# Performance work log

Hardware: AMD Instinct MI355X
Metric: run time of the kernel (lower is better)

## Reference

```python
"""Hybrid parallel-branch decoder trunk (causal), DEPTH layers plus a final RMSNorm.

Each layer:
  h  = RMSNorm(x)
  one combined input projection of h -> [GLA q | k | v | z_a | gate-lowrank | conv B | C | xc | z_c | merge gates]
  branch A: gated linear attention (GLA, chunked), per-head RMSNorm, * silu(z_a), proj to D_MODEL
  branch B: short gated conv  B * causal_dwconv3(C * xc), * silu(z_c), proj to D_MODEL
  merge: sigmoid(g_a) * y_a + sigmoid(g_c) * y_c, then one output projection, residual add
  per-layer embedding: r += sigmoid(RMSNorm(r) W_pg) * (p[i] W_pe)
Inputs:  x (BATCH, SEQ, D_MODEL), p (DEPTH, BATCH, SEQ, 256), per-layer weights stacked on DEPTH.
Output:  (BATCH, SEQ, D_MODEL)
"""
import jax, jax.numpy as jnp
from jax import lax
import numpy as np

D_MODEL = 1024
BATCH = 2
SEQ = 8192
DEPTH = 1

GLA_HEADS = 4
GLA_DK = 128
GLA_DV = 256
GLA_KW = GLA_HEADS * GLA_DK
GLA_VW = GLA_HEADS * GLA_DV
GATE_RANK = 16
GATE_NORMALIZER = 16.0
GLA_CHUNK = 64
CONV_WIDTH = 1024
CONV_K = 3
PLE_DIM = 256
EPS = 1e-6

SPLITS = [GLA_KW, GLA_KW, GLA_VW, GLA_VW, GATE_RANK,
          CONV_WIDTH, CONV_WIDTH, CONV_WIDTH, CONV_WIDTH,
          D_MODEL, D_MODEL]
IN_COLS = sum(SPLITS)


def rms_norm(x, g):
    xf = x.astype(jnp.float32)
    y = xf * lax.rsqrt(jnp.mean(xf * xf, axis=-1, keepdims=True) + EPS)
    return (y * g.astype(jnp.float32)).astype(x.dtype)


def gla_chunked(q, k, v, gk):
    """Causal GLA: S_t = diag(exp(gk_t)) S_{t-1} + k_t^T v_t ; o_t = q_t S_t.
    q, k, gk: (B, S, H, DK); v: (B, S, H, DV). Returns (B, S, H, DV) float32."""
    bsz, s, h, dk = q.shape
    dv = v.shape[-1]
    n = s // GLA_CHUNK

    def to_chunks(t):
        return t.astype(jnp.float32).reshape(bsz, n, GLA_CHUNK, h, t.shape[-1]).transpose(1, 0, 3, 2, 4)

    q, k, v, gk = to_chunks(q) * (dk ** -0.5), to_chunks(k), to_chunks(v), to_chunks(gk)
    b = jnp.cumsum(gk, axis=3)
    b_last = b[:, :, :, -1:, :]
    q_in = q * jnp.exp(b)
    k_in = k * jnp.exp(-b)
    k_dec = k * jnp.exp(b_last - b)
    causal = jnp.tril(jnp.ones((GLA_CHUNK, GLA_CHUNK), dtype=bool))
    a = jnp.where(causal, jnp.einsum('nbhid,nbhjd->nbhij', q_in, k_in), 0.0)
    o_intra = jnp.einsum('nbhij,nbhjv->nbhiv', a, v)
    decay = jnp.exp(b_last[:, :, :, 0, :])

    def step(state, xs):
        q_n, k_n, v_n, d_n = xs
        o_n = jnp.einsum('bhcd,bhdv->bhcv', q_n, state)
        state = d_n[..., None] * state + jnp.einsum('bhcd,bhcv->bhdv', k_n, v_n)
        return state, o_n

    state0 = jnp.zeros((bsz, h, dk, dv), jnp.float32)
    _, o_inter = lax.scan(step, state0, (q_in, k_dec, v, decay))
    o = o_intra + o_inter
    return o.transpose(1, 0, 3, 2, 4).reshape(bsz, s, h, dv)


def causal_dwconv(u, w):
    """u: (B, S, C); w: (K, C). y_t = sum_k w[k] * u_{t-K+1+k}."""
    s = u.shape[1]
    u_pad = jnp.pad(u, ((0, 0), (CONV_K - 1, 0), (0, 0)))
    y = w[0] * u_pad[:, 0:s, :]
    for j in range(1, CONV_K):
        y = y + w[j] * u_pad[:, j:j + s, :]
    return y


def setup_inputs(seed: int = 0) -> dict:
    key = jax.random.key(seed)
    ks = jax.random.split(key, 20)
    nrm = lambda k, shape, scale: jax.random.normal(k, shape, jnp.float32) * scale
    gain = lambda k, shape: 1.0 + 0.05 * jax.random.normal(k, shape, jnp.float32)
    return {
        "x": nrm(ks[0], (BATCH, SEQ, D_MODEL), 1.0),
        "p": nrm(ks[1], (DEPTH, BATCH, SEQ, PLE_DIM), 1.0),
        "norm_mix_g": gain(ks[2], (DEPTH, D_MODEL)),
        "w_in": nrm(ks[3], (DEPTH, D_MODEL, IN_COLS), D_MODEL ** -0.5),
        "b_merge": nrm(ks[4], (DEPTH, 2 * D_MODEL), 0.02),
        "w_gk2": nrm(ks[5], (DEPTH, GATE_RANK, GLA_KW), GATE_RANK ** -0.5),
        "b_gk": nrm(ks[6], (DEPTH, GLA_KW), 0.02),
        "gla_norm_g": gain(ks[7], (DEPTH, GLA_DV)),
        "conv_w": nrm(ks[8], (DEPTH, CONV_K, CONV_WIDTH), CONV_K ** -0.5),
        "w_branch_a": nrm(ks[9], (DEPTH, GLA_VW, D_MODEL), GLA_VW ** -0.5),
        "w_branch_c": nrm(ks[10], (DEPTH, CONV_WIDTH, D_MODEL), CONV_WIDTH ** -0.5),
        "w_out": nrm(ks[11], (DEPTH, D_MODEL, D_MODEL), D_MODEL ** -0.5),
        "norm_ple_g": gain(ks[12], (DEPTH, D_MODEL)),
        "w_ple_gate": nrm(ks[13], (DEPTH, D_MODEL, D_MODEL), D_MODEL ** -0.5),
        "w_ple_proj": nrm(ks[14], (DEPTH, PLE_DIM, D_MODEL), PLE_DIM ** -0.5),
        "norm_final_g": gain(ks[15], (D_MODEL,)),
    }


def reference(x, p, norm_mix_g, w_in, b_merge, w_gk2, b_gk, gla_norm_g, conv_w,
              w_branch_a, w_branch_c, w_out, norm_ple_g, w_ple_gate, w_ple_proj,
              norm_final_g):
    bsz, s, _ = x.shape
    idx = np.cumsum(SPLITS)[:-1].tolist()
    for i in range(DEPTH):
        h = rms_norm(x, norm_mix_g[i])
        proj = jnp.einsum('bsd,dc->bsc', h, w_in[i])
        (q, k, v, z_a, gk_low, cb, cc, xc, z_c, g_a, g_c) = jnp.split(proj, idx, axis=-1)

        gk = jax.nn.log_sigmoid((jnp.einsum('bsr,rk->bsk', gk_low, w_gk2[i]) + b_gk[i]).astype(jnp.float32)) / GATE_NORMALIZER
        o = gla_chunked(q.reshape(bsz, s, GLA_HEADS, GLA_DK),
                        k.reshape(bsz, s, GLA_HEADS, GLA_DK),
                        v.reshape(bsz, s, GLA_HEADS, GLA_DV),
                        gk.reshape(bsz, s, GLA_HEADS, GLA_DK))
        o = rms_norm(o, gla_norm_g[i]).reshape(bsz, s, GLA_VW).astype(x.dtype)
        y_a = jnp.einsum('bsv,vd->bsd', o * jax.nn.silu(z_a), w_branch_a[i])

        u = causal_dwconv(cc * xc, conv_w[i])
        y_c = jnp.einsum('bsc,cd->bsd', (cb * u) * jax.nn.silu(z_c), w_branch_c[i])

        b_ga, b_gc = b_merge[i][:D_MODEL], b_merge[i][D_MODEL:]
        merged = jax.nn.sigmoid(g_a + b_ga) * y_a + jax.nn.sigmoid(g_c + b_gc) * y_c
        x = x + jnp.einsum('bsd,de->bse', merged, w_out[i])

        ple_gate = jax.nn.sigmoid(jnp.einsum('bsd,de->bse', rms_norm(x, norm_ple_g[i]), w_ple_gate[i]))
        x = x + ple_gate * jnp.einsum('bsq,qd->bsd', p[i], w_ple_proj[i])
    return rms_norm(x, norm_final_g)
```

## Files before the change

### kernel.hip

```cpp
#include <hip/hip_runtime.h>
#include <hip/hip_cooperative_groups.h>
#include <cstdio>
#include <cstdint>
namespace cg = cooperative_groups;
namespace pg8 {
#define PG8_LAS __attribute__((address_space(3)))
typedef unsigned short bf16_t;
typedef short bf16x8 __attribute__((ext_vector_type(8)));
typedef float f32x4 __attribute__((ext_vector_type(4)));
typedef unsigned u32x4 __attribute__((ext_vector_type(4)));
constexpr int BM = 256, BK = 64, HALF = 128, HTB = HALF * BK * 2  , STAGE_BYTES = 8 * HTB, NXCD = 8, WGM = 8;

__host__ __device__ __forceinline__ int lds_byte(int r, int c) { const int st = (r >> 4) * 2 + (c >> 5), rr = r & 15, cc = c & 31, ob = rr * 64 + cc * 2; return st * 1024 + (ob ^ (((ob >> 9) & 1) << 5)); }
__host__ __device__ __forceinline__ void stage_rc(int b, int& R, int& C) { const int st = b / 1024, sb = b % 1024, swz = sb ^ (((sb >> 9) & 1) << 5); R = (st >> 1) * 16 + swz / 64; C = (st & 1) * 32 + (swz % 64) / 2; }
__host__ __device__ __forceinline__ int perm32(int rho) { const int n = rho >> 4, i = rho & 15; return 8 * (i >> 2) + 4 * n + (i & 3); }

struct Unit { int pm, pn; };
struct Gemm { const bf16_t* A; const bf16_t* Bt; int M, N, K; };

struct StaticOrder {
    int nM, nN, nwg, G, c;
    __host__ __device__ void init(int M, int N, int G_, int c_) { nM = M / BM; nN = N / BM; nwg = nM * nN; G = G_; c = c_; }
    __host__ __device__ bool next(int i, Unit& u) const {
        const long L = (long)i * G + c; if (L >= nwg) return false;
        int wgid = (int)L; { const int q = nwg / NXCD, r = nwg % NXCD, xcd = wgid % NXCD, off = wgid / NXCD; wgid = (xcd < r ? xcd * (q + 1) : r * (q + 1) + (xcd - r) * q) + off; }
        const int nig = WGM * nN, gid = wgid / nig, fm = gid * WGM, gsz = (nM - fm) < WGM ? (nM - fm) : WGM;
        u.pm = fm + ((wgid % nig) % gsz); u.pn = (wgid % nig) / gsz; return true;
    }
    __device__ __forceinline__ void a_ready(const Unit&) const {}
    __device__ __forceinline__ void done(const Unit&) const {}
};

__device__ __forceinline__ unsigned cvt_pk_bf16(float lo, float hi) { unsigned r; asm volatile("v_cvt_pk_bf16_f32 %0, %1, %2" : "=v"(r) : "v"(lo), "v"(hi)); return r; }
typedef float f32x2 __attribute__((ext_vector_type(2)));
typedef unsigned u32x2 __attribute__((ext_vector_type(2)));
__device__ __forceinline__ float bf_lo(unsigned w) { return __uint_as_float(w << 16); }
__device__ __forceinline__ float bf_hi(unsigned w) { return __uint_as_float(w & 0xffff0000u); }
__device__ __forceinline__ float fsigmoid(float v) { return __builtin_amdgcn_rcpf(1.f + __expf(-v)); }
__device__ __forceinline__ float fsilu(float v) { return v * __builtin_amdgcn_rcpf(1.f + __expf(-v)); }
__device__ __forceinline__ u32x4 pack8(const f32x4 a, const f32x4 b) { u32x4 w; w.x = cvt_pk_bf16(a[0], a[1]); w.y = cvt_pk_bf16(a[2], a[3]); w.z = cvt_pk_bf16(b[0], b[1]); w.w = cvt_pk_bf16(b[2], b[3]); return w; }
__device__ __forceinline__ void unpack8(const u32x4 w, f32x4& a, f32x4& b) { a = (f32x4){bf_lo(w.x), bf_hi(w.x), bf_lo(w.y), bf_hi(w.y)}; b = (f32x4){bf_lo(w.z), bf_hi(w.z), bf_lo(w.w), bf_hi(w.w)}; }
__device__ __forceinline__ f32x4 silu4(f32x4 v) { return (f32x4){fsilu(v[0]), fsilu(v[1]), fsilu(v[2]), fsilu(v[3])}; }
__device__ __forceinline__ f32x4 sigm4(f32x4 v) { return (f32x4){fsigmoid(v[0]), fsigmoid(v[1]), fsigmoid(v[2]), fsigmoid(v[3])}; }

struct EpiIn {
    static constexpr bool PERM = true, AFTER_DRAIN = false, MIDK = false;
    bf16_t *QK, *ACAT, *SZA, *WCX, *R, *SGC; const float* b_merge; int mid_t;
    __device__ __forceinline__ void mid(f32x4 (&)[2][2][4][2], const Unit&, int, int, int, int) const {}
    __device__ __forceinline__ void operator()(const f32x4 (&acc)[2][2][4][2], const Unit& u, int wr, int wc, int fr, int fq) const {
        const int pn = u.pn, row0 = u.pm * BM + wr * 64 + fr, c8 = wc * 32 + 8 * fq;
        __builtin_amdgcn_sched_barrier(0); asm volatile("s_nop 15\n\ts_nop 15\n\ts_nop 15\n\ts_nop 15" ::: "memory"); __builtin_amdgcn_sched_barrier(0);
        if (pn < 12) {
            bf16_t* base; int ldc, colt; const bool act = pn >= 8;
            if (pn < 4) { base = QK; ldc = 1024; colt = pn * 256; } else if (pn < 8) { base = ACAT; ldc = 2048; colt = (pn - 4) * 256; } else { base = SZA; ldc = 1024; colt = (pn - 8) * 256; }
#pragma unroll
            for (int ai = 0; ai < 2; ++ai)
#pragma unroll
                for (int m = 0; m < 4; ++m) { bf16_t* rowp = base + (size_t)(row0 + ai * HALF + m * 16) * ldc + colt + c8;
#pragma unroll
                    for (int bj = 0; bj < 2; ++bj) { f32x4 v0 = acc[ai][bj][m][0], v1 = acc[ai][bj][m][1]; if (act) { v0 = silu4(v0); v1 = silu4(v1); }
                        *(u32x4*)(rowp + bj * HALF) = pack8(v0, v1); } }
        } else if (pn < 28) {
            const bool isw = pn < 20; const int j = isw ? pn - 12 : pn - 20; bf16_t* base = isw ? WCX : ACAT + 1024; const int ldc = isw ? 1024 : 2048;
#pragma unroll
            for (int ai = 0; ai < 2; ++ai)
#pragma unroll
                for (int m = 0; m < 4; ++m) { bf16_t* rowp = base + (size_t)(row0 + ai * HALF + m * 16) * ldc + j * HALF + c8;
                    f32x4 b0 = acc[ai][1][m][0], b1 = acc[ai][1][m][1]; if (!isw) { b0 = silu4(b0); b1 = silu4(b1); }
                    *(u32x4*)rowp = pack8(acc[ai][0][m][0] * b0, acc[ai][0][m][1] * b1); }
        } else {
            const int j = pn - 28, ch = j * HALF + c8;
            const f32x4 ba0 = *(const f32x4*)(b_merge + ch), ba1 = *(const f32x4*)(b_merge + ch + 4), bc0 = *(const f32x4*)(b_merge + 1024 + ch), bc1 = *(const f32x4*)(b_merge + 1024 + ch + 4);
#pragma unroll
            for (int ai = 0; ai < 2; ++ai)
#pragma unroll
                for (int m = 0; m < 4; ++m) { const size_t off = (size_t)(row0 + ai * HALF + m * 16) * 1024 + ch;
                    const f32x4 sa0 = sigm4(acc[ai][0][m][0] + ba0), sa1 = sigm4(acc[ai][0][m][1] + ba1), sc0 = sigm4(acc[ai][1][m][0] + bc0), sc1 = sigm4(acc[ai][1][m][1] + bc1);
                    f32x4 r0, r1;
#pragma unroll
                    for (int e = 0; e < 4; ++e) { r0[e] = sa0[e] * __builtin_amdgcn_rcpf(sc0[e]); r1[e] = sa1[e] * __builtin_amdgcn_rcpf(sc1[e]); }
                    *(u32x4*)(R + off) = pack8(r0, r1); *(u32x4*)(SGC + off) = pack8(sc0, sc1); }
        }
    }
};
struct EpiPlain {
    static constexpr bool PERM = true, AFTER_DRAIN = false, MIDK = false;
    bf16_t* O; int ldc; int mid_t;
// ... 151 lines not shown
            const char* a1 = cA + (size_t)(t + 1) * kstep;
            const char* a2 = last ? nA : cA + (size_t)(t + 2) * kstep; const char* b2 = last ? nB : cB + (size_t)(t + 2) * kstep;
            const char* a3 = a2 + kstep; const char* b3 = b2 + kstep;
            if (last && has_next) S.a_ready(nxt);
            if constexpr (SP2) {
            PG8_LDB(B0, 0, 0); PG8_LDB(B1, 0, 1); PG8_SCHED; PG8_LDA(At, 0, 0); PG8_STAGE(PG8_SA(1, 1), a1 + hstep, voffA);
            PG8_WAIT_V(8); PG8_WAIT_L(0); PG8_BAR; PG8_MMA(0, 0, At, B0); PG8_MMA(0, 1, At, B1); PG8_BAR; PG8_SCHED;
            PG8_LDA(At, 0, 1); PG8_STAGE(PG8_SB(0, 0), b2, voffB); PG8_STAGE(PG8_SB(0, 1), b2 + hstep, voffB); PG8_STAGE(PG8_SA(0, 0), a2, voffA);
            PG8_WAIT_V(8); PG8_WAIT_L(0); PG8_BAR; PG8_MMA(1, 0, At, B0); PG8_MMA(1, 1, At, B1); PG8_BAR; PG8_SCHED;
            PG8_LDB(B0, 1, 0); PG8_LDB(B1, 1, 1); PG8_SCHED; PG8_LDA(At, 1, 0); PG8_STAGE(PG8_SA(0, 1), a2 + hstep, voffA);
            PG8_WAIT_V(8); PG8_WAIT_L(0); PG8_BAR; PG8_MMA(0, 0, At, B0); PG8_MMA(0, 1, At, B1); PG8_BAR; PG8_SCHED;
            PG8_LDA(At, 1, 1); PG8_STAGE(PG8_SB(1, 0), b3, voffB); PG8_STAGE(PG8_SB(1, 1), b3 + hstep, voffB); PG8_STAGE(PG8_SA(1, 0), a3, voffA);
            PG8_WAIT_V(8); PG8_WAIT_L(0); PG8_BAR; PG8_MMA(1, 0, At, B0); PG8_MMA(1, 1, At, B1); PG8_BAR; PG8_SCHED;
            } else {
            PG8_LDB(B0, 0, 0); PG8_SCHED; PG8_LDA(At, 0, 0); PG8_STAGE(PG8_SA(1, 1), a1 + hstep, voffA);
            PG8_WAIT_L(8); PG8_BAR; PG8_WAIT_L(0); PG8_MMA(0, 0, At, B0); PG8_BAR; PG8_SCHED;
            PG8_LDB(B1, 0, 1); PG8_STAGE(PG8_SB(0, 0), b2, voffB);
            PG8_BAR; PG8_WAIT_L(0); PG8_MMA(0, 1, At, B1); PG8_BAR;
            PG8_LDA(At, 0, 1); PG8_STAGE(PG8_SA(0, 0), a2, voffA);
            PG8_BAR; PG8_WAIT_L(0); PG8_MMA(1, 0, At, B0); PG8_BAR; PG8_SCHED;
            PG8_STAGE(PG8_SB(0, 1), b2 + hstep, voffB);
            PG8_WAIT_V(6); PG8_BAR; PG8_MMA(1, 1, At, B1); PG8_BAR;
            PG8_LDB(B0, 1, 0); PG8_SCHED; PG8_LDA(At, 1, 0); PG8_STAGE(PG8_SA(0, 1), a2 + hstep, voffA);
            PG8_WAIT_L(8); PG8_BAR; PG8_WAIT_L(0); PG8_MMA(0, 0, At, B0); PG8_BAR; PG8_SCHED;
            PG8_LDB(B1, 1, 1); PG8_STAGE(PG8_SB(1, 0), b3, voffB);
            PG8_BAR; PG8_WAIT_L(0); PG8_MMA(0, 1, At, B1); PG8_BAR;
            PG8_LDA(At, 1, 1); PG8_STAGE(PG8_SA(1, 0), a3, voffA);
            PG8_BAR; PG8_WAIT_L(0); PG8_MMA(1, 0, At, B0); PG8_BAR; PG8_SCHED;
            PG8_STAGE(PG8_SB(1, 1), b3 + hstep, voffB);
            PG8_WAIT_V(6); PG8_BAR; PG8_MMA(1, 1, At, B1); PG8_BAR;
            }
        }
        if constexpr (ALIGN_EPI) { if (wr == 0) PG8_BAR; }
        if constexpr (!Epi::AFTER_DRAIN) { E(acc, cur, wr, wc, fr, fq); S.done(cur); }
        if (!has_next) break;
#pragma unroll
        for (int a = 0; a < 2; ++a)
#pragma unroll
            for (int b = 0; b < 2; ++b)
#pragma unroll
                for (int m = 0; m < 4; ++m)
#pragma unroll
                    for (int n = 0; n < 2; ++n) acc[a][b][m][n] = (f32x4){0.f, 0.f, 0.f, 0.f};
        cur = nxt; cA = nA; cB = nB; ++ui;
        if constexpr (ALIGN_EPI) { if (wr == 1) PG8_BAR; }
    }
    PG8_WAIT_V(0);
    if constexpr (!ALIGN_EPI) { if (wr == 0) PG8_BAR; }
    PG8_BAR;
    if constexpr (Epi::AFTER_DRAIN) { E.fused(acc, cur, wr, wc, fr, fq, lds, wid, lane); S.done(cur); }
#undef PG8_SA
#undef PG8_SB
#undef PG8_STAGE
#undef PG8_LDA
#undef PG8_LDB
#undef PG8_MMA
#undef PG8_WAIT_V
#undef PG8_WAIT_L
#undef PG8_BAR
#undef PG8_SCHED
}
}

constexpr int T_TOK = 16384, SEQ = 8192, DM = 1024, IN_COLS = 9232, NCHUNK = SEQ / 64;
constexpr float EPS = 1e-6f;
constexpr int NWAVES = 8, NTHREADS = 512;
constexpr size_t MiB = 1u << 20;
constexpr size_t WS_CTL = 0, CTL_ZERO_BYTES = 1 * MiB;
constexpr size_t WS_WIN = 1 * MiB;
constexpr size_t WS_GKLOW = 19 * MiB;
constexpr size_t WS_DECAY = 20 * MiB;
constexpr size_t WS_ROWSS2 = 21 * MiB;
constexpr size_t WS_QK = 22 * MiB;
constexpr size_t WS_ACAT = 54 * MiB;
constexpr size_t WS_SZA = 118 * MiB;
constexpr size_t WS_WCX = 150 * MiB;
constexpr size_t WS_US = 182 * MiB;
constexpr size_t WS_WCAT = 246 * MiB;
constexpr size_t WS_WOUT = 250 * MiB;
constexpr size_t WS_WPG = 252 * MiB;
constexpr size_t WS_WPE = 254 * MiB;
constexpr size_t WS_END = 256 * MiB;
constexpr size_t OUT_H = 0, OUT_PB = 32 * MiB, OUT_AMAT = 40 * MiB;
constexpr int RING_BYTES = 131072, LDS_BYTES = 147456;

#define LAS __attribute__((address_space(3)))
typedef unsigned short bf16_t;
typedef float f32x4 __attribute__((ext_vector_type(4)));
typedef unsigned u32x4 __attribute__((ext_vector_type(4)));
typedef unsigned u32x2 __attribute__((ext_vector_type(2)));
using pg8::cvt_pk_bf16; using pg8::bf_lo; using pg8::bf_hi;
#define LDS_WAIT() asm volatile("s_waitcnt lgkmcnt(0)" ::: "memory")
__device__ __forceinline__ float bf2f(bf16_t v) { return __uint_as_float((unsigned)v << 16); }
__device__ __forceinline__ float wave_sum(float v) {
#pragma unroll
    for (int o = 1; o < 64; o <<= 1) v += __shfl_xor(v, o);
    return v;
}

struct Params {
    const float *x, *p, *norm_mix_g, *w_in, *b_merge, *w_gk2, *b_gk, *gla_norm_g, *conv_w, *w_a, *w_c, *w_out, *norm_ple_g, *w_pg, *w_pe, *norm_final_g;
    float* out; unsigned char* ws; int ph_lo, ph_hi;
};

__device__ __forceinline__ void transpose_item(const float* src, int srcN, int col0, int k0, bf16_t* dst, int dstK, int drow0, int dk0, const float* kscale, LAS float* scr, int lane) {
#pragma unroll 8
    for (int i = 0; i < 32; ++i) { const int kk = 2 * i + (lane >> 5); float v = src[(size_t)(k0 + kk) * srcN + col0 + (lane & 31)]; if (kscale) v *= kscale[k0 + kk]; scr[kk * 33 + (lane & 31)] = v; }
    LDS_WAIT(); asm volatile("" ::: "memory");
    const int c = lane & 7;
#pragma unroll
    for (int j = 0; j < 4; ++j) { const int n = (lane >> 3) + 8 * j; const LAS float* s = scr + (8 * c) * 33 + n;
        u32x4 o; o.x = cvt_pk_bf16(s[0 * 33], s[1 * 33]); o.y = cvt_pk_bf16(s[2 * 33], s[3 * 33]); o.z = cvt_pk_bf16(s[4 * 33], s[5 * 33]); o.w = cvt_pk_bf16(s[6 * 33], s[7 * 33]);
        *(u32x4*)(dst + (size_t)(drow0 + n) * dstK + dk0 + k0 + 8 * c) = o; }
    LDS_WAIT(); asm volatile("" ::: "memory");
}
__device__ __forceinline__ int win_colmap(int np) {
    const int tile = np >> 8, r = np & 255;
    if (tile < 12) return np;
    if (tile < 20) { const int j = tile - 12; return r < 128 ? 4112 + 128 * j + r : 5136 + 128 * j + (r - 128); }
    if (tile < 28) { const int j = tile - 20; return r < 128 ? 3088 + 128 * j + r : 6160 + 128 * j + (r - 128); }
    const int j = tile - 28; return r < 128 ? 7184 + 128 * j + r : 8208 + 128 * j + (r - 128);
}
__device__ __forceinline__ void p0_prologue(const Params& P, LAS unsigned char* lds, int tid, int lane, int wave, int vcu, int G) {
    bf16_t* WIN_T = (bf16_t*)(P.ws + WS_WIN); bf16_t* WCAT_T = (bf16_t*)(P.ws + WS_WCAT); bf16_t* WOUT_T = (bf16_t*)(P.ws + WS_WOUT); bf16_t* WPG_T = (bf16_t*)(P.ws + WS_WPG); bf16_t* WPE_T = (bf16_t*)(P.ws + WS_WPE);
    bf16_t* H = (bf16_t*)((unsigned char*)P.out + OUT_H); bf16_t* PB = (bf16_t*)((unsigned char*)P.out + OUT_PB); float* GKLOW = (float*)(P.ws + WS_GKLOW);
    LAS float* scr = (LAS float*)(lds + wave * 16384);
    const int gw = vcu * NWAVES + wave, NGW = G * NWAVES;
    constexpr int I_IN = 16 * 288, I_SQ = 16 * 32, I_PE = 4 * 32, NITEMS = I_IN + 4 * I_SQ + I_PE;
    for (int it = gw; it < NITEMS; it += NGW) {
        int r = it;
        if (r < I_IN) { const int kb = r / 288, nb = r % 288; transpose_item(P.w_in, IN_COLS, win_colmap(32 * nb), 64 * kb, WIN_T, 1024, 32 * nb, 0, nullptr, scr, lane); continue; } r -= I_IN;
        const int kb = r / 32 % 16, nb = r % 32, which = r / I_SQ;
        if (which == 0) transpose_item(P.w_a, 1024, 32 * nb, 64 * kb, WCAT_T, 2048, 32 * nb, 0, nullptr, scr, lane);
        else if (which == 1) transpose_item(P.w_c, 1024, 32 * nb, 64 * kb, WCAT_T, 2048, 32 * nb, 1024, nullptr, scr, lane);
        else if (which == 2) transpose_item(P.w_out, 1024, 32 * nb, 64 * kb, WOUT_T, 1024, 32 * nb, 0, nullptr, scr, lane);
        else if (which == 3) transpose_item(P.w_pg, 1024, 32 * nb, 64 * kb, WPG_T, 1024, 32 * nb, 0, P.norm_ple_g, scr, lane);
        else { const int r2 = r - 4 * I_SQ; transpose_item(P.w_pe, 1024, 32 * (r2 % 32), 64 * (r2 / 32), WPE_T, 256, 32 * (r2 % 32), 0, nullptr, scr, lane); }
    }
    for (int e = vcu * NTHREADS + tid; e < T_TOK * 256 / 8; e += G * NTHREADS) { const f32x4 a = *(const f32x4*)(P.p + (size_t)e * 8), b = *(const f32x4*)(P.p + (size_t)e * 8 + 4);
        *(u32x4*)(PB + (size_t)e * 8) = pg8::pack8(a, b); }
    __syncthreads();
    LAS float* WgT = (LAS float*)lds;
    for (int e = tid; e < 16 * 1024; e += NTHREADS) { const int k = e >> 4, c = e & 15; WgT[c * 1024 + k] = P.w_in[(size_t)k * IN_COLS + 3072 + c]; }
    __syncthreads();
    f32x4 gv[4];
#pragma unroll
    for (int j = 0; j < 4; ++j) gv[j] = *(const f32x4*)(P.norm_mix_g + 4 * lane + 256 * j);
    for (int pr = gw; pr < T_TOK / 2; pr += NGW) {
        f32x4 hv[2][4];
#pragma unroll
        for (int r = 0; r < 2; ++r) { const float* xr = P.x + (size_t)(2 * pr + r) * DM; float ss = 0.f;
#pragma unroll
            for (int j = 0; j < 4; ++j) { hv[r][j] = *(const f32x4*)(xr + 4 * lane + 256 * j); ss += (hv[r][j][0] * hv[r][j][0] + hv[r][j][1] * hv[r][j][1]) + (hv[r][j][2] * hv[r][j][2] + hv[r][j][3] * hv[r][j][3]); }
            const float rstd = 1.0f / sqrtf(wave_sum(ss) * (1.f / DM) + EPS);
            bf16_t* hr = H + (size_t)(2 * pr + r) * DM;
#pragma unroll
            for (int j = 0; j < 4; ++j) { hv[r][j] = hv[r][j] * rstd * gv[j]; u32x2 w; w.x = cvt_pk_bf16(hv[r][j][0], hv[r][j][1]); w.y = cvt_pk_bf16(hv[r][j][2], hv[r][j][3]); *(u32x2*)(hr + 4 * lane + 256 * j) = w; } }
        float a[32];
#pragma unroll
        for (int c = 0; c < 16; ++c) { float s0 = 0.f, s1 = 0.f;
#pragma unroll
            for (int j = 0; j < 4; ++j) { const f32x4 w = *(const LAS f32x4*)(WgT + c * 1024 + 4 * lane + 256 * j);
                s0 += (hv[0][j][0] * w[0] + hv[0][j][1] * w[1]) + (hv[0][j][2] * w[2] + hv[0][j][3] * w[3]); s1 += (hv[1][j][0] * w[0] + hv[1][j][1] * w[1]) + (hv[1][j][2] * w[2] + hv[1][j][3] * w[3]); }
            a[c] = s0; a[16 + c] = s1; }
#pragma unroll
        for (int o = 32, n = 16; n >= 1; o >>= 1, n >>= 1) { const bool up = (lane & o) != 0;
#pragma unroll
// ... 107 lines not shown
#pragma unroll
                for (int g = 0; g < 4; ++g) dnxt[g] = *(const f32x4*)(DECAY + (ubase + 4 * (size_t)(n + 1)) * 128 + 32 * kq + 8 * g + 4 * hh);
            }
        }
        if (wave < 2) {
            const int ra = 32 * wave + r32;
            f32x16 acc;
#pragma unroll
            for (int e = 0; e < 16; ++e) acc[e] = 0.f;
#pragma unroll
            for (int s = 0; s < 4; ++s) { const bf16x8 a = lds_frag(bufc + B_AM + ra * 128 + ((((2 * s + hh) ^ ((ra >> 1) & 7))) << 4)), bv = lds_frag(bufc + B_VT + r32 * 128 + ((((2 * s + hh) ^ ((r32 >> 1) & 7))) << 4));
                acc = __builtin_amdgcn_mfma_f32_32x32x16_bf16(a, bv, acc, 0, 0, 0); }
#pragma unroll
            for (int s = 0; s < 8; ++s) { const bf16x8 a = lds_frag(bufc + B_QI + ra * 256 + ((((2 * s + hh) ^ (ra & 15))) << 4)), bs = lds_frag(stc + r32 * 256 + ((((2 * s + hh) ^ (r32 & 15))) << 4));
                acc = __builtin_amdgcn_mfma_f32_32x32x16_bf16(a, bs, acc, 0, 0, 0); }
            bf16_t* orow = O + (size_t)(b * SEQ + n * 64 + 32 * wave + 4 * hh) * 1024 + h * 256 + dvs * 32 + r32;
#pragma unroll
            for (int e = 0; e < 16; ++e) orow[(size_t)((e & 3) + 8 * (e >> 2)) * 1024] = f2bf(acc[e]);
        } else if (wave < 6) {
            const int ra = 32 * kq + r32;
#pragma unroll
            for (int e = 0; e < 16; ++e) accS[e] *= dcur[e >> 2][e & 3];
#pragma unroll
            for (int s = 0; s < 4; ++s) { const bf16x8 a = lds_frag(bufc + B_KDT + ra * 128 + ((((2 * s + hh) ^ ((ra >> 1) & 7))) << 4)), bv = lds_frag(bufc + B_VT + r32 * 128 + ((((2 * s + hh) ^ ((r32 >> 1) & 7))) << 4));
                accS = __builtin_amdgcn_mfma_f32_32x32x16_bf16(a, bv, accS, 0, 0, 0); }
#pragma unroll
            for (int g = 0; g < 4; ++g) { u32x2 w; w.x = cvt_pk_c(accS[4 * g], accS[4 * g + 1]); w.y = cvt_pk_c(accS[4 * g + 2], accS[4 * g + 3]);
                *(LAS u32x2*)(stn + r32 * 256 + ((((4 * kq + g) ^ (r32 & 15))) << 4) + 8 * hh) = w; }
#pragma unroll
            for (int g = 0; g < 4; ++g) dcur[g] = dnxt[g];
        } else {
            if (n + 1 < 128) SCAN_VWRITE(nxt);
        }
        asm volatile("s_waitcnt vmcnt(0)" ::: "memory"); __syncthreads();
    }
#undef SCAN_STAGE
#undef SCAN_VWRITE
}

__device__ __forceinline__ void gla_fin(const Params& P, int lane, int gw, int NGW) {
    const bf16_t* O = (const bf16_t*)(P.ws + WS_QK); const bf16_t* SZA = (const bf16_t*)(P.ws + WS_SZA); const bf16_t* WCX = (const bf16_t*)(P.ws + WS_WCX); bf16_t* ACAT = (bf16_t*)(P.ws + WS_ACAT);
    f32x4 gn[2]; gn[0] = *(const f32x4*)(P.gla_norm_g + ((8 * lane) & 255)); gn[1] = *(const f32x4*)(P.gla_norm_g + ((8 * lane) & 255) + 4);
    f32x4 cw[2][3][2];
#pragma unroll
    for (int j = 0; j < 2; ++j)
#pragma unroll
        for (int k = 0; k < 3; ++k) { cw[j][k][0] = *(const f32x4*)(P.conv_w + k * 1024 + 512 * j + 8 * lane); cw[j][k][1] = *(const f32x4*)(P.conv_w + k * 1024 + 512 * j + 8 * lane + 4); }
    for (int t = gw; t < T_TOK; t += NGW) {
        const int tl = t & (SEQ - 1);
#pragma unroll
        for (int j = 0; j < 2; ++j) {
            const size_t c0 = (size_t)512 * j + 8 * lane;
            f32x4 o0, o1, z0, z1; pg8::unpack8(*(const u32x4*)(O + (size_t)t * 1024 + c0), o0, o1); pg8::unpack8(*(const u32x4*)(SZA + (size_t)t * 1024 + c0), z0, z1);
            float ss = ((o0[0] * o0[0] + o0[1] * o0[1]) + (o0[2] * o0[2] + o0[3] * o0[3])) + ((o1[0] * o1[0] + o1[1] * o1[1]) + (o1[2] * o1[2] + o1[3] * o1[3]));
#pragma unroll
            for (int m = 1; m < 32; m <<= 1) ss += __shfl_xor(ss, m);
            const float rstd = 1.0f / sqrtf(ss * (1.f / 256.f) + EPS);
            *(u32x4*)(ACAT + (size_t)t * 2048 + c0) = pg8::pack8(o0 * rstd * gn[0] * z0, o1 * rstd * gn[1] * z1);
            f32x4 g0, g1, a0, a1, b0, b1, c0v, c1v; pg8::unpack8(*(const u32x4*)(ACAT + (size_t)t * 2048 + 1024 + c0), g0, g1);
            pg8::unpack8(*(const u32x4*)(WCX + (size_t)t * 1024 + c0), c0v, c1v);
            if (tl >= 1) pg8::unpack8(*(const u32x4*)(WCX + (size_t)(t - 1) * 1024 + c0), b0, b1); else { b0 = (f32x4){0.f, 0.f, 0.f, 0.f}; b1 = b0; }
            if (tl >= 2) pg8::unpack8(*(const u32x4*)(WCX + (size_t)(t - 2) * 1024 + c0), a0, a1); else { a0 = (f32x4){0.f, 0.f, 0.f, 0.f}; a1 = a0; }
            const f32x4 u0 = cw[j][0][0] * a0 + cw[j][1][0] * b0 + cw[j][2][0] * c0v, u1 = cw[j][0][1] * a1 + cw[j][1][1] * b1 + cw[j][2][1] * c1v;
            *(u32x4*)(ACAT + (size_t)t * 2048 + 1024 + c0) = pg8::pack8(g0 * u0, g1 * u1);
        }
    }
}

__device__ __forceinline__ void final_norm(const Params& P, int lane, int gw, int NGW) {
    const float* RS3 = (const float*)(P.ws + WS_GKLOW);
    f32x4 gv[4];
#pragma unroll
    for (int j = 0; j < 4; ++j) gv[j] = *(const f32x4*)(P.norm_final_g + 4 * lane + 256 * j);
    for (int row = gw; row < T_TOK; row += NGW) {
        const f32x4* rs = (const f32x4*)(RS3 + (size_t)row * 16); const f32x4 q0 = rs[0], q1 = rs[1], q2 = rs[2], q3 = rs[3];
        const float ss = ((q0[0] + q0[1]) + (q0[2] + q0[3])) + ((q1[0] + q1[1]) + (q1[2] + q1[3])) + ((q2[0] + q2[1]) + (q2[2] + q2[3])) + ((q3[0] + q3[1]) + (q3[2] + q3[3]));
        const float rstd = 1.0f / sqrtf(ss * (1.f / DM) + EPS);
        float* o = P.out + (size_t)row * DM;
#pragma unroll
        for (int j = 0; j < 4; ++j) { const f32x4 v = *(const f32x4*)(o + 4 * lane + 256 * j); *(f32x4*)(o + 4 * lane + 256 * j) = v * rstd * gv[j]; }
    }
}

constexpr int N_PHASES = 9;
#ifndef SKIPMASK
#define SKIPMASK 0
#endif
#ifndef MK_N_LAUNCHES
#define MK_N_LAUNCHES 1
#endif
__global__ void __launch_bounds__(NTHREADS, 2) mk_fwd(Params P) {
    extern __shared__ __attribute__((aligned(16))) unsigned char lds_raw[];
    LAS unsigned char* lds = (LAS unsigned char*)lds_raw;
    cg::grid_group grid = cg::this_grid();
    const int tid = threadIdx.x, lane = tid & 63, wave = __builtin_amdgcn_readfirstlane(tid >> 6);
    const int G = gridDim.x, bx = blockIdx.x, vcu = (G % 8 == 0) ? (bx % 8) * (G / 8) + bx / 8 : bx;
    const int lo = P.ph_lo, hi = P.ph_hi;
#define IN(k) (lo <= (k) && (k) < hi)
#define SEAM(k) do { if (IN(k) && IN((k) + 1)) { asm volatile("s_waitcnt vmcnt(0) lgkmcnt(0)" ::: "memory"); grid.sync(); } } while (0)
    bf16_t* WIN_T = (bf16_t*)(P.ws + WS_WIN); bf16_t* WCAT_T = (bf16_t*)(P.ws + WS_WCAT); bf16_t* WOUT_T = (bf16_t*)(P.ws + WS_WOUT); bf16_t* WPG_T = (bf16_t*)(P.ws + WS_WPG); bf16_t* WPE_T = (bf16_t*)(P.ws + WS_WPE);
    bf16_t* H = (bf16_t*)((unsigned char*)P.out + OUT_H); bf16_t* PB = (bf16_t*)((unsigned char*)P.out + OUT_PB);
    bf16_t* QK = (bf16_t*)(P.ws + WS_QK); bf16_t* ACAT = (bf16_t*)(P.ws + WS_ACAT); bf16_t* SZA = (bf16_t*)(P.ws + WS_SZA); bf16_t* WCX = (bf16_t*)(P.ws + WS_WCX);
    bf16_t* RB = (bf16_t*)(P.ws + WS_US); bf16_t* SGC = RB + (size_t)T_TOK * 1024; bf16_t* MERGED = SZA; bf16_t* PE = WCX; bf16_t* X2B = QK;
    float* ROWSS2 = (float*)(P.ws + WS_ROWSS2); float* ROWSS3 = (float*)(P.ws + WS_GKLOW);

    if (IN(0) && !(SKIPMASK & 1)) { p0_prologue(P, lds, tid, lane, wave, vcu, G); }
    SEAM(0);
    if (IN(1) && !(SKIPMASK & 2)) {
        pg8::Gemm g{H, WIN_T, T_TOK, 7168, 1024}; pg8::StaticOrder S; S.init(T_TOK, 7168, G, bx);
        pg8::EpiIn E{QK, ACAT, SZA, WCX, RB, SGC, P.b_merge, -1};
        pg8::gemm_phase<pg8::EpiIn, pg8::StaticOrder, true, true>(lds, g, S, E);
    }
    SEAM(1);
    if (IN(2) && !(SKIPMASK & 4)) { gla_prep(P, lds, tid, lane, wave, vcu, G); }
    SEAM(2);
    if (IN(3) && !(SKIPMASK & 8)) { if (bx < 64) gla_scan(P, lds, tid, lane, wave, bx & 7, bx >> 3); }
    SEAM(3);
    if (IN(4) && !(SKIPMASK & 16)) { gla_fin(P, lane, vcu * NWAVES + wave, G * NWAVES); }
    SEAM(4);
    if (IN(5) && !(SKIPMASK & 32)) {
        { pg8::Gemm g{H, WIN_T, T_TOK, 9216, 1024}; pg8::PairOrder L; L.S.init(T_TOK, 1024, G, bx); pg8::EpiIn E{QK, ACAT, SZA, WCX, RB, SGC, P.b_merge, -1};
          pg8::gemm_phase<pg8::EpiIn, pg8::PairOrder, true, true>(lds, g, L, E); }
        { pg8::Gemm g{PB, WPE_T, T_TOK, 1024, 256}; pg8::StaticOrder S; S.init(T_TOK, 1024, G, bx); pg8::EpiPlain E{PE, 1024, -1};
          pg8::gemm_phase<pg8::EpiPlain, pg8::StaticOrder, false, true>(lds, g, S, E); }
        { pg8::Gemm g{ACAT, WCAT_T, T_TOK, 1024, 2048}; pg8::StaticOrder S; S.init(T_TOK, 1024, G, bx); pg8::EpiMerge E{RB, SGC, MERGED, 16};
          pg8::gemm_phase<pg8::EpiMerge, pg8::StaticOrder, false, true>(lds, g, S, E); }
    }
    SEAM(5);
    if (IN(6) && !(SKIPMASK & 64)) {
        pg8::Gemm g{MERGED, WOUT_T, T_TOK, 1024, 1024}; pg8::StaticOrder S; S.init(T_TOK, 1024, G, bx);
        pg8::EpiOut E{P.x, P.out, X2B, ROWSS2, -1};
        pg8::gemm_phase<pg8::EpiOut, pg8::StaticOrder, false, true>(lds, g, S, E);
    }
    SEAM(6);
    if (IN(7) && !(SKIPMASK & 128)) {
        pg8::Gemm g{X2B, WPG_T, T_TOK, 1024, 1024}; pg8::StaticOrder S; S.init(T_TOK, 1024, G, bx);
        pg8::EpiPle E{P.out, PE, ROWSS2, ROWSS3, -1};
        pg8::gemm_phase<pg8::EpiPle, pg8::StaticOrder, false, true>(lds, g, S, E);
    }
    SEAM(7);
    if (IN(8) && !(SKIPMASK & 256)) { final_norm(P, lane, vcu * NWAVES + wave, G * NWAVES); }
#undef IN
#undef SEAM
}

extern "C" void kernel_launch(void* const* d_in, const int* in_sizes, int n_in, void* d_out, int out_size, void* d_ws, size_t ws_size, hipStream_t stream) {
    static int grid = 0;
    if (grid == 0) {
        if (n_in != 16 || in_sizes[0] != T_TOK * DM || out_size != T_TOK * DM || ws_size < WS_END) { fprintf(stderr, "kernel_launch: unexpected shapes (n_in %d, in0 %d, out %d, ws %zu)\n", n_in, n_in > 0 ? in_sizes[0] : -1, out_size, ws_size); grid = -1; return; }
        int dev = 0, cus = 0, per_cu = 0;
        if (hipGetDevice(&dev) != hipSuccess || hipDeviceGetAttribute(&cus, hipDeviceAttributeMultiprocessorCount, dev) != hipSuccess) { grid = -1; return; }
        if (hipFuncSetAttribute((const void*)mk_fwd, hipFuncAttributeMaxDynamicSharedMemorySize, LDS_BYTES) != hipSuccess) { fprintf(stderr, "kernel_launch: hipFuncSetAttribute failed\n"); grid = -1; return; }
        if (hipOccupancyMaxActiveBlocksPerMultiprocessor(&per_cu, (const void*)mk_fwd, NTHREADS, LDS_BYTES) != hipSuccess || per_cu < 1) { fprintf(stderr, "kernel_launch: occupancy query says %d\n", per_cu); per_cu = 1; }
        (void)hipGetLastError();
        grid = cus;
    }
    if (grid < 0) return;
    Params p{};
    const float** dst = (const float**)&p;
    for (int i = 0; i < 16; ++i) dst[i] = (const float*)d_in[i];
    p.out = (float*)d_out; p.ws = (unsigned char*)d_ws;
#if MK_N_LAUNCHES == 1
    p.ph_lo = 0; p.ph_hi = N_PHASES;
    void* args[] = {&p};
    hipError_t e = hipLaunchCooperativeKernel((const void*)mk_fwd, dim3(grid), dim3(NTHREADS), args, LDS_BYTES, stream);
    if (e != hipSuccess) fprintf(stderr, "kernel_launch: cooperative launch failed: %s (grid %d)\n", hipGetErrorString(e), grid);
#else
    for (int ph = 0; ph < N_PHASES; ++ph) { p.ph_lo = ph; p.ph_hi = ph + 1; hipLaunchKernelGGL(mk_fwd, dim3(grid), dim3(NTHREADS), LDS_BYTES, stream, p); }
#endif
}
```

Before: 1.205 ms.

## Replace cooperative grid.sync with hierarchical per-XCD atomic barrier

Swaps the cooperative-groups grid barrier between phases for a custom two-level barrier. Blocks first arrive on a per-XCD counter, and only the last block of each XCD arrives on a global counter, which cuts cross-die atomic traffic on each sync. It adds a spin timeout escape, a memset of the control area before every launch, and a larger LDS reservation for barrier state. Risks include correctness bugs if the XCD counts are read before all blocks have posted, and the extra memset and LDS possibly affecting occupancy.

```diff
diff --git a/kernel.hip b/kernel.hip
--- a/kernel.hip
+++ b/kernel.hip
@@ -1,8 +1,6 @@
 #include <hip/hip_runtime.h>
-#include <hip/hip_cooperative_groups.h>
 #include <cstdio>
 #include <cstdint>
-namespace cg = cooperative_groups;
 namespace pg8 {
 #define PG8_LAS __attribute__((address_space(3)))
 typedef unsigned short bf16_t;
@@ -320,7 +318,7 @@
 constexpr size_t WS_WPE = 254 * MiB;
 constexpr size_t WS_END = 256 * MiB;
 constexpr size_t OUT_H = 0, OUT_PB = 32 * MiB, OUT_AMAT = 40 * MiB;
-constexpr int RING_BYTES = 131072, LDS_BYTES = 147456;
+constexpr int RING_BYTES = 131072, LDS_BYTES = 163840, MISC_OFF = LDS_BYTES - 256;
 
 #define LAS __attribute__((address_space(3)))
 typedef unsigned short bf16_t;
@@ -594,6 +592,76 @@
     }
 }
 
+#define RLX_AGENT __ATOMIC_RELAXED, __HIP_MEMORY_SCOPE_AGENT
+#define XB_TMO      128
+#define XB_XCNT(j)  (256  + 64 * (j))
+#define XB_XSUB(j)  (1280 + 64 * (j))
+#define XB_XGEN(j)  (2304 + 64 * (j))
+#define XB_TOP      3328
+#define XB_TOPGEN   3392
+#define XCD_BAR_WORDS 3456
+#define XB_SPIN_CAP (1u << 18)
+
+__device__ __forceinline__ unsigned xb_ld(unsigned* p)              { return __hip_atomic_load(p, __ATOMIC_RELAXED, __HIP_MEMORY_SCOPE_AGENT); }
+__device__ __forceinline__ unsigned xb_add(unsigned* p, unsigned v) { return __hip_atomic_fetch_add(p, v, __ATOMIC_RELAXED, __HIP_MEMORY_SCOPE_AGENT); }
+__device__ __forceinline__ unsigned xb_xcc_id() { return (unsigned)__builtin_amdgcn_s_getreg((3 << 11) | 20) & 0xFu; }
+#define XB_SPIN(cond, bar) do { unsigned _sp = 0; while (cond) { __builtin_amdgcn_s_sleep(1); \
+    if ((++_sp & 255u) == 0u) { if (xb_ld(&(bar)[XB_TMO])) break; if (_sp > XB_SPIN_CAP) { atomicAdd(&(bar)[XB_TMO], 1u); break; } } } } while (0)
+
+struct XcdBarrier {
+    unsigned* bar; unsigned x;
+    volatile LAS unsigned* st;
+};
+
+__device__ __forceinline__ XcdBarrier xcd_barrier_post(unsigned* bar, volatile LAS unsigned* st) {
+    XcdBarrier b; b.bar = bar; b.x = xb_xcc_id(); b.st = st;
+    if (threadIdx.x == 0) (void)xb_add(&bar[XB_XCNT(b.x)], 1u);
+    return b;
+}
+__device__ __forceinline__ void xcd_barrier_complete(unsigned* bar, unsigned x, unsigned& nloc, unsigned& nx) {
+    const unsigned G = gridDim.x * gridDim.y * gridDim.z;
+    unsigned sum, cnt, mine, sp = 0u;
+    for (;;) {
+        sum = 0u; cnt = 0u; mine = 0u;
+#pragma unroll
+        for (unsigned j = 0; j < 16; ++j) { const unsigned c = xb_ld(&bar[XB_XCNT(j)]); sum += c; cnt += (c > 0u) ? 1u : 0u; mine = (j == x) ? c : mine; }
+        if (sum == G) break;
+        __builtin_amdgcn_s_sleep(1);
+        if ((++sp & 255u) == 0u) { if (xb_ld(&bar[XB_TMO])) break; if (sp > XB_SPIN_CAP) { atomicAdd(&bar[XB_TMO], 1u); break; } }
+    }
+    nloc = mine > 0u ? mine : 1u; nx = cnt > 0u ? cnt : 1u;
+}
+
+__device__ __forceinline__ void xcd_barrier(const XcdBarrier& b) {
+    asm volatile("s_waitcnt vmcnt(0)" ::: "memory");
+    __syncthreads();
+    if (threadIdx.x == 0) {
+        unsigned* bar = b.bar;
+        __builtin_amdgcn_s_waitcnt(0);
+        unsigned nloc = b.st[0], nx = b.st[1];
+        if (nloc == 0u) { xcd_barrier_complete(bar, b.x, nloc, nx); b.st[0] = nloc; b.st[1] = nx; }
+        const unsigned old = xb_add(&bar[XB_XSUB(b.x)], 1u);
+        const unsigned gen = old / nloc;
+        if (old + 1u == (gen + 1u) * nloc) {
+            __builtin_amdgcn_fence(__ATOMIC_RELEASE, "agent");
+            asm volatile("s_waitcnt vmcnt(0)" ::: "memory");
+            const unsigned og = xb_add(&bar[XB_TOP], 1u);
+            const unsigned tg = og / nx;
+            if (og + 1u == (tg + 1u) * nx) xb_add(&bar[XB_TOPGEN], 1u);
+            else XB_SPIN(xb_ld(&bar[XB_TOPGEN]) == tg, bar);
+            __builtin_amdgcn_fence(__ATOMIC_ACQUIRE, "agent");
+            xb_add(&bar[XB_XGEN(b.x)], 1u);
+            asm volatile("s_waitcnt vmcnt(0)" ::: "memory");
+        } else {
+            XB_SPIN(xb_ld(&bar[XB_XGEN(b.x)]) == gen, bar);
+            __builtin_amdgcn_fence(__ATOMIC_ACQUIRE, "agent");
+            asm volatile("s_waitcnt vmcnt(0)" ::: "memory");
+        }
+    }
+    __syncthreads();
+}
+
+
 constexpr int N_PHASES = 9;
 #ifndef SKIPMASK
 #define SKIPMASK 0
@@ -604,12 +672,14 @@
 __global__ void __launch_bounds__(NTHREADS, 2) mk_fwd(Params P) {
     extern __shared__ __attribute__((aligned(16))) unsigned char lds_raw[];
     LAS unsigned char* lds = (LAS unsigned char*)lds_raw;
-    cg::grid_group grid = cg::this_grid();
     const int tid = threadIdx.x, lane = tid & 63, wave = __builtin_amdgcn_readfirstlane(tid >> 6);
     const int G = gridDim.x, bx = blockIdx.x, vcu = (G % 8 == 0) ? (bx % 8) * (G / 8) + bx / 8 : bx;
     const int lo = P.ph_lo, hi = P.ph_hi;
+    if (tid < 64) ((LAS unsigned*)(lds + MISC_OFF))[tid] = 0u;
+    __syncthreads();
+    XcdBarrier bar = xcd_barrier_post((unsigned*)(P.ws + WS_CTL) + 1024, (volatile LAS unsigned*)(lds + MISC_OFF) + 8);
 #define IN(k) (lo <= (k) && (k) < hi)
-#define SEAM(k) do { if (IN(k) && IN((k) + 1)) { asm volatile("s_waitcnt vmcnt(0) lgkmcnt(0)" ::: "memory"); grid.sync(); } } while (0)
+#define SEAM(k) do { if (IN(k) && IN((k) + 1)) xcd_barrier(bar); } while (0)
     bf16_t* WIN_T = (bf16_t*)(P.ws + WS_WIN); bf16_t* WCAT_T = (bf16_t*)(P.ws + WS_WCAT); bf16_t* WOUT_T = (bf16_t*)(P.ws + WS_WOUT); bf16_t* WPG_T = (bf16_t*)(P.ws + WS_WPG); bf16_t* WPE_T = (bf16_t*)(P.ws + WS_WPE);
     bf16_t* H = (bf16_t*)((unsigned char*)P.out + OUT_H); bf16_t* PB = (bf16_t*)((unsigned char*)P.out + OUT_PB);
     bf16_t* QK = (bf16_t*)(P.ws + WS_QK); bf16_t* ACAT = (bf16_t*)(P.ws + WS_ACAT); bf16_t* SZA = (bf16_t*)(P.ws + WS_SZA); bf16_t* WCX = (bf16_t*)(P.ws + WS_WCX);
@@ -668,6 +738,7 @@
         grid = cus;
     }
     if (grid < 0) return;
+    if (hipMemsetAsync((char*)d_ws + WS_CTL, 0, 65536, stream) != hipSuccess) { fprintf(stderr, "kernel_launch: hipMemsetAsync failed\n"); return; }
     Params p{};
     const float** dst = (const float**)&p;
     for (int i = 0; i < 16; ++i) dst[i] = (const float*)d_in[i];
```

Measured after the change: 1.018 ms. 15.5% less time.
